# Kernel optimization log

Measured on AMD Instinct MI355X. Metric: run time of the kernel, lower is better.

The kernel has to match this reference:

```python
"""Hybrid bidirectional encoder layer: parallel multi-scale pooling mixer and 2-D neighbourhood attention, merged by sigmoid gates, followed by a squared-ReLU MLP.

Inputs:
  x_prompt (BATCH, SEQ, D_MODEL)
  x_sample (DEC_BATCH, DEC_SEQ, D_MODEL)
  per-layer weights stacked along a leading DEPTH axis.
Outputs: (y_prompt (BATCH, SEQ, D_MODEL), y_sample (DEC_BATCH, DEC_SEQ, D_MODEL)).
"""
import jax, jax.numpy as jnp
from jax import lax
import numpy as np

D_MODEL = 1024
BATCH = 8
SEQ = 8192
DEPTH = 1
DEC_BATCH = 8
DEC_SEQ = 2048

GRID_W = 64
POOL_WIDTH = D_MODEL // 2
POOL_GROUPS = 4
POOL_GROUP_W = POOL_WIDTH // POOL_GROUPS
POOL_WINDOWS = (2, 4, 8, 16)
NA_HEADS = 8
NA_HEAD_DIM = 64
NA_WIDTH = NA_HEADS * NA_HEAD_DIM
NA_ROWS_MAX = 8
NA_COLS = 16
NA_KEY_COLS = 2 * NA_COLS
N_COL_BLOCKS = GRID_W // NA_COLS
D_FF = 4 * D_MODEL
N_BRANCH = 2
IN_WIDTH = POOL_WIDTH + 3 * NA_WIDTH + N_BRANCH * D_MODEL
RMS_EPS = 1e-6
NEG_INF = -1e30


def _rmsnorm(x, g):
    xf = x.astype(jnp.float32)
    var = jnp.mean(xf * xf, axis=-1, keepdims=True)
    return (xf * lax.rsqrt(var + RMS_EPS) * g.astype(jnp.float32)).astype(x.dtype)


def _multiscale_pool(p, w_grp, scale):
    """p: (B,S,POOL_WIDTH). Group g: centred mean over POOL_WINDOWS[g] positions minus the token,
    then per-group linear map and per-channel scale."""
    b, s, _ = p.shape
    pf = p.astype(jnp.float32)
    csum = jnp.concatenate([jnp.zeros((b, 1, POOL_WIDTH), jnp.float32), jnp.cumsum(pf, axis=1)], axis=1)
    t = np.arange(s)
    outs = []
    for g, w in enumerate(POOL_WINDOWS):
        lo = np.clip(t - w // 2, 0, s)
        hi = np.clip(t + w // 2, 0, s)
        cnt = jnp.asarray(hi - lo, jnp.float32)[None, :, None]
        sl = slice(g * POOL_GROUP_W, (g + 1) * POOL_GROUP_W)
        cg = csum[..., sl]
        mean = (jnp.take(cg, jnp.asarray(hi), axis=1) - jnp.take(cg, jnp.asarray(lo), axis=1)) / cnt
        outs.append(mean - pf[..., sl])
    pooled = jnp.stack(outs, axis=2).astype(p.dtype)
    mixed = jnp.einsum('bsgc,gcd->bsgd', pooled, w_grp).reshape(b, s, POOL_WIDTH)
    return mixed * scale


def _na_tables(rows):
    """Static index tables for the clamped min(8,ROWS) x 16 neighbourhood."""
    kr = min(NA_ROWS_MAX, rows)
    r = np.arange(rows)
    rs = np.clip(r - kr // 2, 0, rows - kr)
    row_idx = rs[:, None] + np.arange(kr)[None, :]
    dr = row_idx - r[:, None]
    c0 = np.arange(N_COL_BLOCKS) * NA_COLS
    kcs = np.clip(c0 - NA_COLS // 2, 0, GRID_W - NA_KEY_COLS)
    col_idx = kcs[:, None] + np.arange(NA_KEY_COLS)[None, :]
    qcol = c0[:, None] + np.arange(NA_COLS)[None, :]
    cs = np.clip(qcol - NA_COLS // 2, 0, GRID_W - NA_COLS)
    kc = col_idx[:, None, :]
    dc = kc - qcol[:, :, None]
    col_valid = (kc >= cs[..., None]) & (kc < cs[..., None] + NA_COLS)
    return kr, row_idx, dr, col_idx, dc, col_valid


def _neighbourhood_attention(q, k, v, rpb):
    """q,k,v: (B,S,NA_WIDTH) on a (ROWS, GRID_W) grid; rpb: (H, 2*NA_ROWS_MAX-1, 2*NA_COLS-1)."""
    b, s, _ = q.shape
    rows = s // GRID_W
    kr, row_idx, dr, col_idx, dc, col_valid = _na_tables(rows)
    dr_i = jnp.asarray(dr + NA_ROWS_MAX - 1)[:, None, None, :, None]
    dc_i = jnp.asarray(np.clip(dc + NA_COLS - 1, 0, 2 * NA_COLS - 2))[None, :, :, None, :]
    bias = rpb.astype(jnp.float32)[:, dr_i, dc_i]
    bias = jnp.where(jnp.asarray(col_valid)[None, None, :, :, None, :], bias, NEG_INF)
    row_idx_j = jnp.asarray(row_idx)
    col_idx_j = jnp.asarray(col_idx)
    scale = NA_HEAD_DIM ** -0.5
    grid = (b, rows, GRID_W, NA_HEADS, NA_HEAD_DIM)

    def one(args):
        qe, ke, ve = args
        qb = qe.reshape(rows, N_COL_BLOCKS, NA_COLS, NA_HEADS, NA_HEAD_DIM)
        kb = ke[row_idx_j][:, :, col_idx_j]
        vb = ve[row_idx_j][:, :, col_idx_j]
        sc = jnp.einsum('rnqhd,rinjhd->hrnqij', qb, kb,
                        preferred_element_type=jnp.float32) * scale + bias
        sh = sc.shape
        pr = jax.nn.softmax(sc.reshape(sh[:4] + (kr * NA_KEY_COLS,)), axis=-1).reshape(sh)
        o = jnp.einsum('hrnqij,rinjhd->rnqhd', pr.astype(ve.dtype), vb)
        return o.reshape(s, NA_WIDTH)

    return lax.map(one, (q.reshape(grid), k.reshape(grid), v.reshape(grid)))


def _layer(x, norm_mix, w_in, b_gate, w_pool_grp, pool_scale, w_pool_proj, rpb,
           w_na_proj, w_out, norm_mlp, w_ff1, w_ff2):
    xn = _rmsnorm(x, norm_mix)
    z = xn @ w_in
    o1 = POOL_WIDTH
    o2 = o1 + NA_WIDTH
    o3 = o2 + NA_WIDTH
    o4 = o3 + NA_WIDTH
    p, q, k, v, g = z[..., :o1], z[..., o1:o2], z[..., o2:o3], z[..., o3:o4], z[..., o4:]
    gates = jax.nn.sigmoid(g + b_gate)
    g_pool, g_na = gates[..., :D_MODEL], gates[..., D_MODEL:]
    pool_out = _multiscale_pool(p, w_pool_grp, pool_scale) @ w_pool_proj
    na_out = _neighbourhood_attention(q, k, v, rpb) @ w_na_proj
    x = x + (g_pool * pool_out + g_na * na_out) @ w_out
    xn = _rmsnorm(x, norm_mlp)
    hid = jnp.square(jax.nn.relu(xn @ w_ff1))
    return x + hid @ w_ff2


def _trunk(x, norm_mix, w_in, b_gate, w_pool_grp, pool_scale, w_pool_proj, rpb,
           w_na_proj, w_out, norm_mlp, w_ff1, w_ff2, norm_final):
    for l in range(DEPTH):
        x = _layer(x, norm_mix[l], w_in[l], b_gate[l], w_pool_grp[l], pool_scale[l],
                   w_pool_proj[l], rpb[l], w_na_proj[l], w_out[l], norm_mlp[l],
                   w_ff1[l], w_ff2[l])
    return _rmsnorm(x, norm_final)


def setup_inputs(seed: int = 0) -> dict:
    key = jax.random.key(seed)
    ks = jax.random.split(key, 16)
    f32 = jnp.float32
    nrm = lambda k, shape, s: jax.random.normal(k, shape, f32) * s
    return {
        "x_prompt": nrm(ks[0], (BATCH, SEQ, D_MODEL), 1.0),
        "x_sample": nrm(ks[1], (DEC_BATCH, DEC_SEQ, D_MODEL), 1.0),
        "norm_mix": 1.0 + nrm(ks[2], (DEPTH, D_MODEL), 0.02),
        "w_in": nrm(ks[3], (DEPTH, D_MODEL, IN_WIDTH), D_MODEL ** -0.5),
        "b_gate": nrm(ks[4], (DEPTH, N_BRANCH * D_MODEL), 0.1),
        "w_pool_grp": nrm(ks[5], (DEPTH, POOL_GROUPS, POOL_GROUP_W, POOL_GROUP_W), POOL_GROUP_W ** -0.5),
        "pool_scale": 1.0 + nrm(ks[6], (DEPTH, POOL_WIDTH), 0.02),
        "w_pool_proj": nrm(ks[7], (DEPTH, POOL_WIDTH, D_MODEL), POOL_WIDTH ** -0.5),
        "rpb": nrm(ks[8], (DEPTH, NA_HEADS, 2 * NA_ROWS_MAX - 1, 2 * NA_COLS - 1), 0.1),
        "w_na_proj": nrm(ks[9], (DEPTH, NA_WIDTH, D_MODEL), NA_WIDTH ** -0.5),
        "w_out": nrm(ks[10], (DEPTH, D_MODEL, D_MODEL), D_MODEL ** -0.5),
        "norm_mlp": 1.0 + nrm(ks[11], (DEPTH, D_MODEL), 0.02),
        "w_ff1": nrm(ks[12], (DEPTH, D_MODEL, D_FF), D_MODEL ** -0.5),
        "w_ff2": nrm(ks[13], (DEPTH, D_FF, D_MODEL), D_FF ** -0.5),
        "norm_final": 1.0 + nrm(ks[14], (D_MODEL,), 0.02),
    }


def reference(x_prompt, x_sample, norm_mix, w_in, b_gate, w_pool_grp, pool_scale, w_pool_proj,
              rpb, w_na_proj, w_out, norm_mlp, w_ff1, w_ff2, norm_final):
    y_prompt = _trunk(x_prompt, norm_mix, w_in, b_gate, w_pool_grp, pool_scale, w_pool_proj, rpb,
                      w_na_proj, w_out, norm_mlp, w_ff1, w_ff2, norm_final)
    y_sample = _trunk(x_sample, norm_mix, w_in, b_gate, w_pool_grp, pool_scale, w_pool_proj, rpb,
                      w_na_proj, w_out, norm_mlp, w_ff1, w_ff2, norm_final)
    return (y_prompt, y_sample)
```

## Files before the change

### kernel.hip

```cpp
#include <hip/hip_runtime.h>
#include <hip/hip_cooperative_groups.h>
#include <cstdio>
#include <cstdint>
namespace cg = cooperative_groups;
namespace pg8 {
#define PG8_LAS __attribute__((address_space(3)))
typedef unsigned short bf16_t;
typedef short bf16x8 __attribute__((ext_vector_type(8)));
typedef float f32x4 __attribute__((ext_vector_type(4)));
typedef unsigned u32x4 __attribute__((ext_vector_type(4)));
constexpr int BM = 256, BK = 64, HALF = 128, HTB = HALF * BK * 2  , STAGE_BYTES = 8 * HTB, NXCD = 8, WGM = 8;

__host__ __device__ __forceinline__ int lds_byte(int r, int c) { const int st = (r >> 4) * 2 + (c >> 5), rr = r & 15, cc = c & 31, ob = rr * 64 + cc * 2; return st * 1024 + (ob ^ (((ob >> 9) & 1) << 5)); }
__host__ __device__ __forceinline__ void stage_rc(int b, int& R, int& C) { const int st = b / 1024, sb = b % 1024, swz = sb ^ (((sb >> 9) & 1) << 5); R = (st >> 1) * 16 + swz / 64; C = (st & 1) * 32 + (swz % 64) / 2; }
__host__ __device__ __forceinline__ int perm32(int rho) { const int n = rho >> 4, i = rho & 15; return 8 * (i >> 2) + 4 * n + (i & 3); }

struct Unit { int pm, pn; };
struct Gemm { const bf16_t* A; const bf16_t* Bt; int M, N, K; };

struct StaticOrder {
    int nM, nN, nwg, G, c;
    __host__ __device__ void init(int M, int N, int G_, int c_) { nM = M / BM; nN = N / BM; nwg = nM * nN; G = G_; c = c_; }
    __host__ __device__ bool next(int i, Unit& u) const {
        const long L = (long)i * G + c; if (L >= nwg) return false;
        int wgid = (int)L; { const int q = nwg / NXCD, r = nwg % NXCD, xcd = wgid % NXCD, off = wgid / NXCD; wgid = (xcd < r ? xcd * (q + 1) : r * (q + 1) + (xcd - r) * q) + off; }
        const int nig = WGM * nN, gid = wgid / nig, fm = gid * WGM, gsz = (nM - fm) < WGM ? (nM - fm) : WGM;
        u.pm = fm + ((wgid % nig) % gsz); u.pn = (wgid % nig) / gsz; return true;
    }
    __device__ __forceinline__ void a_ready(const Unit&) const {}
    __device__ __forceinline__ void done(const Unit&) const {}
};

__device__ __forceinline__ unsigned cvt_pk_bf16(float lo, float hi) { unsigned r; asm volatile("v_cvt_pk_bf16_f32 %0, %1, %2" : "=v"(r) : "v"(lo), "v"(hi)); return r; }
typedef float f32x2 __attribute__((ext_vector_type(2)));
__device__ __forceinline__ float bf_lo(unsigned w) { return __uint_as_float(w << 16); }
__device__ __forceinline__ float bf_hi(unsigned w) { return __uint_as_float(w & 0xffff0000u); }
__device__ __forceinline__ float sigmoidf_fast(float x) { return __builtin_amdgcn_rcpf(1.0f + __builtin_amdgcn_exp2f(-1.4426950408889634f * x)); }
__device__ __forceinline__ u32x4 pack8(const f32x4 v0, const f32x4 v1) { u32x4 w; w.x = cvt_pk_bf16(v0[0], v0[1]); w.y = cvt_pk_bf16(v0[2], v0[3]); w.z = cvt_pk_bf16(v1[0], v1[1]); w.w = cvt_pk_bf16(v1[2], v1[3]); return w; }
__device__ __forceinline__ void unpack8(const u32x4 w, f32x4& v0, f32x4& v1) { v0 = (f32x4){bf_lo(w.x), bf_hi(w.x), bf_lo(w.y), bf_hi(w.y)}; v1 = (f32x4){bf_lo(w.z), bf_hi(w.z), bf_lo(w.w), bf_hi(w.w)}; }

struct EpiZ {
    static constexpr bool PERM = true, AFTER_DRAIN = false;
    bf16_t* ZP; bf16_t* GT; const float* bgate;
    __device__ __forceinline__ void operator()(const f32x4 (&acc)[2][2][4][2], const Unit& u, int wr, int wc, int fr, int fq) const {
        const int row0 = u.pm * BM + wr * 64 + fr; const bool gate = u.pn >= 8;
        const int col0 = (u.pn & 7) * BM + wc * 32 + 8 * fq;
        bf16_t* base = gate ? GT : ZP;
        f32x4 bv[2][2];
#pragma unroll
        for (int bj = 0; bj < 2; ++bj)
#pragma unroll
            for (int n = 0; n < 2; ++n) bv[bj][n] = gate ? *(const f32x4*)(bgate + col0 + bj * HALF + 4 * n) : (f32x4){0.f, 0.f, 0.f, 0.f};
#pragma unroll
        for (int ai = 0; ai < 2; ++ai)
#pragma unroll
            for (int m = 0; m < 4; ++m) { bf16_t* rowp = base + (size_t)(row0 + ai * HALF + m * 16) * 2048 + col0;
#pragma unroll
                for (int bj = 0; bj < 2; ++bj) { f32x4 v0 = acc[ai][bj][m][0], v1 = acc[ai][bj][m][1];
                    if (gate) { v0 += bv[bj][0]; v1 += bv[bj][1];
#pragma unroll
                        for (int e = 0; e < 4; ++e) { v0[e] = sigmoidf_fast(v0[e]); v1[e] = sigmoidf_fast(v1[e]); } }
                    *(u32x4*)(rowp + bj * HALF) = pack8(v0, v1); } }
    }
};
template <bool ADD> struct EpiMix {
    static constexpr bool PERM = true, AFTER_DRAIN = false;
    bf16_t* MIX; const bf16_t* GT; int gcol0;
    __device__ __forceinline__ void operator()(const f32x4 (&acc)[2][2][4][2], const Unit& u, int wr, int wc, int fr, int fq) const {
        const int row0 = u.pm * BM + wr * 64 + fr; const int col0 = u.pn * BM + wc * 32 + 8 * fq;
#pragma unroll
        for (int ai = 0; ai < 2; ++ai)
#pragma unroll
            for (int m = 0; m < 4; ++m) { const size_t row = (size_t)(row0 + ai * HALF + m * 16);
#pragma unroll
                for (int bj = 0; bj < 2; ++bj) {
                    const u32x4 gw = *(const u32x4*)(GT + row * 2048 + gcol0 + col0 + bj * HALF);
                    f32x4 g0, g1; unpack8(gw, g0, g1);
                    f32x4 v0 = acc[ai][bj][m][0] * g0, v1 = acc[ai][bj][m][1] * g1;
                    bf16_t* op = MIX + row * 1024 + col0 + bj * HALF;
                    if (ADD) { const u32x4 ow = *(const u32x4*)op; f32x4 o0, o1; unpack8(ow, o0, o1); v0 += o0; v1 += o1; }
                    *(u32x4*)op = pack8(v0, v1); } }
    }
};
template <bool FINAL> struct EpiRes {
    static constexpr bool PERM = true, AFTER_DRAIN = false;
    const float* xa; const float* xb; int msplit;
    float* X1; bf16_t* X1G; const float* gmlp; float* SS;
    __device__ __forceinline__ void operator()(const f32x4 (&acc)[2][2][4][2], const Unit& u, int wr, int wc, int fr, int fq) const {
        const int row0 = u.pm * BM + wr * 64 + fr; const int col0 = u.pn * BM + wc * 32 + 8 * fq;
        const float* xs = (u.pm * BM < msplit) ? xa : xb - (size_t)msplit * 1024;
        f32x4 gv[2][2];
        if (!FINAL) {
#pragma unroll
            for (int bj = 0; bj < 2; ++bj)
#pragma unroll
                for (int n = 0; n < 2; ++n) gv[bj][n] = *(const f32x4*)(gmlp + col0 + bj * HALF + 4 * n);
        }
#pragma unroll
        for (int ai = 0; ai < 2; ++ai)
#pragma unroll
            for (int m = 0; m < 4; ++m) { const size_t row = (size_t)(row0 + ai * HALF + m * 16); float ss = 0.f;
#pragma unroll
                for (int bj = 0; bj < 2; ++bj) { const size_t off = row * 1024 + col0 + bj * HALF;
                    const f32x4 x0 = *(const f32x4*)(xs + off), x1 = *(const f32x4*)(xs + off + 4);
                    const f32x4 v0 = acc[ai][bj][m][0] + x0, v1 = acc[ai][bj][m][1] + x1;
                    *(f32x4*)(X1 + off) = v0; *(f32x4*)(X1 + off + 4) = v1;
                    ss += (v0[0] * v0[0] + v0[1] * v0[1]) + (v0[2] * v0[2] + v0[3] * v0[3]) + (v1[0] * v1[0] + v1[1] * v1[1]) + (v1[2] * v1[2] + v1[3] * v1[3]);
                    if (!FINAL) *(u32x4*)(X1G + off) = pack8(v0 * gv[bj][0], v1 * gv[bj][1]); }
                ss += __shfl_xor(ss, 16); ss += __shfl_xor(ss, 32);
                if (fq == 0) atomicAdd(SS + row, ss); }
    }
};
struct EpiHid {
    static constexpr bool PERM = true, AFTER_DRAIN = false;
    bf16_t* HID; const float* SS; float eps;
// ... 90 lines not shown
            PG8_LDA(At, 0, 1); PG8_STAGE(PG8_SA(0, 0), a2, voffA);
            PG8_BAR; PG8_WAIT_L(0); PG8_MMA(1, 0, At, B0); PG8_BAR; PG8_SCHED;
            PG8_STAGE(PG8_SB(0, 1), b2 + hstep, voffB);
            PG8_WAIT_V(6); PG8_BAR; PG8_MMA(1, 1, At, B1); PG8_BAR;
            PG8_LDB(B0, 1, 0); PG8_SCHED; PG8_LDA(At, 1, 0); PG8_STAGE(PG8_SA(0, 1), a2 + hstep, voffA);
            PG8_WAIT_L(8); PG8_BAR; PG8_WAIT_L(0); PG8_MMA(0, 0, At, B0); PG8_BAR; PG8_SCHED;
            PG8_LDB(B1, 1, 1); PG8_STAGE(PG8_SB(1, 0), b3, voffB);
            PG8_BAR; PG8_WAIT_L(0); PG8_MMA(0, 1, At, B1); PG8_BAR;
            PG8_LDA(At, 1, 1); PG8_STAGE(PG8_SA(1, 0), a3, voffA);
            PG8_BAR; PG8_WAIT_L(0); PG8_MMA(1, 0, At, B0); PG8_BAR; PG8_SCHED;
            PG8_STAGE(PG8_SB(1, 1), b3 + hstep, voffB);
            PG8_WAIT_V(6); PG8_BAR; PG8_MMA(1, 1, At, B1); PG8_BAR;
            }
        }
        if constexpr (ALIGN_EPI) { if (wr == 0) PG8_BAR; }
        if constexpr (!Epi::AFTER_DRAIN) { E(acc, cur, wr, wc, fr, fq); S.done(cur); }
        if (!has_next) break;
#pragma unroll
        for (int a = 0; a < 2; ++a)
#pragma unroll
            for (int b = 0; b < 2; ++b)
#pragma unroll
                for (int m = 0; m < 4; ++m)
#pragma unroll
                    for (int n = 0; n < 2; ++n) acc[a][b][m][n] = (f32x4){0.f, 0.f, 0.f, 0.f};
        cur = nxt; cA = nA; cB = nB; ++ui;
        if constexpr (ALIGN_EPI) { if (wr == 1) PG8_BAR; }
    }
    PG8_WAIT_V(0);
    if constexpr (!ALIGN_EPI) { if (wr == 0) PG8_BAR; }
    PG8_BAR;
    if constexpr (Epi::AFTER_DRAIN) { E.fused(acc, cur, wr, wc, fr, fq, lds, wid, lane); S.done(cur); }
#undef PG8_SA
#undef PG8_SB
#undef PG8_STAGE
#undef PG8_LDA
#undef PG8_LDB
#undef PG8_MMA
#undef PG8_WAIT_V
#undef PG8_WAIT_L
#undef PG8_BAR
#undef PG8_SCHED
}
}

constexpr int D = 1024, MP = 8 * 8192, MS = 8 * 2048, M = MP + MS, FF = 4096, NZ = 4096, PW = 512, NAW = 512;
constexpr float RMS_EPS = 1e-6f;
constexpr size_t MiB = 1u << 20;
constexpr size_t WS_WIN = 0, WS_WPP = 8 * MiB, WS_WNA = 9 * MiB, WS_WOUT = 10 * MiB, WS_WFF1 = 12 * MiB, WS_WFF2 = 20 * MiB;
constexpr size_t WS_SS1 = 28 * MiB, WS_SS2 = 29 * MiB;
constexpr size_t WS_XN = 32 * MiB;
constexpr size_t WS_POOLED = WS_XN, WS_ATTN = WS_XN + (size_t)M * 512 * 2;
constexpr size_t WS_ZP = 192 * MiB;
constexpr size_t WS_GT = 512 * MiB;
constexpr size_t WS_HID = WS_ZP;
constexpr size_t WS_END = 832 * MiB;
static_assert(WS_XN + (size_t)M * 1024 * 2 <= WS_ZP && WS_ZP + (size_t)M * 2048 * 2 <= WS_GT && WS_GT + (size_t)M * 2048 * 2 <= WS_END && WS_HID + (size_t)M * 4096 * 2 <= WS_END, "ws map");

constexpr int NWAVES = 8, LDS_BYTES = 147456;
#define LAS __attribute__((address_space(3)))
typedef unsigned short bf16;
typedef unsigned v4u __attribute__((ext_vector_type(4)));
typedef unsigned v2u __attribute__((ext_vector_type(2)));
typedef float f32x4 __attribute__((ext_vector_type(4)));
typedef short bf16x8 __attribute__((ext_vector_type(8)));
typedef short s16x4 __attribute__((ext_vector_type(4)));
#define LDS_WAIT() asm volatile("s_waitcnt lgkmcnt(0)" ::: "memory")
__device__ __forceinline__ unsigned f2bf(float f) { unsigned u = __builtin_bit_cast(unsigned, f); return (u + 0x7fffu + ((u >> 16) & 1u)) >> 16; }
__device__ __forceinline__ unsigned pk2(float lo, float hi) { return f2bf(lo) | (f2bf(hi) << 16); }
__device__ __forceinline__ float wave_sum(float v) {
#pragma unroll
    for (int o = 1; o < 64; o <<= 1) v += __shfl_xor(v, o);
    return v;
}

struct Args { const float* in[15]; float* out; unsigned char* ws; };

__device__ __forceinline__ void p0_transpose_item(const float* W, int K, int N, bf16* WT, LAS float* scr, int item, int lane) {
    const int nblk = N / 32, kb = item / nblk, nb = item % nblk, k0 = 64 * kb, n0 = 32 * nb;
#pragma unroll 8
    for (int i = 0; i < 32; ++i) { const int kk = 2 * i + (lane >> 5); scr[kk * 33 + (lane & 31)] = W[(size_t)(k0 + kk) * N + n0 + (lane & 31)]; }
    LDS_WAIT(); asm volatile("" ::: "memory");
    const int c = lane & 7;
#pragma unroll
    for (int j = 0; j < 4; ++j) { const int n = (lane >> 3) + 8 * j; const LAS float* s = scr + (8 * c) * 33 + n;
        v4u o; o.x = pk2(s[0 * 33], s[1 * 33]); o.y = pk2(s[2 * 33], s[3 * 33]); o.z = pk2(s[4 * 33], s[5 * 33]); o.w = pk2(s[6 * 33], s[7 * 33]);
        *(v4u*)(WT + (size_t)(n0 + n) * K + k0 + 8 * c) = o; }
    LDS_WAIT(); asm volatile("" ::: "memory");
}

__device__ __forceinline__ void p0_prologue(const Args& a, LAS unsigned char* lds, int gw, int NGW, int wave, int lane) {
    unsigned char* ws = a.ws;
    LAS float* scr = (LAS float*)(lds + wave * 16384);
    constexpr int I_IN = (D / 64) * (NZ / 32), I_NA = (NAW / 64) * (D / 32), I_OUT = (D / 64) * (D / 32), I_F1 = (D / 64) * (FF / 32), I_F2 = (FF / 64) * (D / 32);
    constexpr int NITEMS = I_IN + I_NA + I_OUT + I_F1 + I_F2;
    for (int it = gw; it < NITEMS; it += NGW) {
        int r = it;
        if (r < I_IN) { p0_transpose_item(a.in[3], D, NZ, (bf16*)(ws + WS_WIN), scr, r, lane); continue; } r -= I_IN;
        if (r < I_NA) { p0_transpose_item(a.in[9], NAW, D, (bf16*)(ws + WS_WNA), scr, r, lane); continue; } r -= I_NA;
        if (r < I_OUT) { p0_transpose_item(a.in[10], D, D, (bf16*)(ws + WS_WOUT), scr, r, lane); continue; } r -= I_OUT;
        if (r < I_F1) { p0_transpose_item(a.in[12], D, FF, (bf16*)(ws + WS_WFF1), scr, r, lane); continue; } r -= I_F1;
        p0_transpose_item(a.in[13], FF, D, (bf16*)(ws + WS_WFF2), scr, r, lane);
    }
    {
        const float* wg = a.in[5]; const float* sc = a.in[6]; const float* wp = a.in[7]; bf16* WPP = (bf16*)(ws + WS_WPP);
        for (int it = NGW - 1 - gw; it < 64 * 16; it += NGW) {
            const int cc = it >> 4, nb = it & 15, g = cc >> 4, c0 = (cc & 15) * 8, n = nb * 64 + lane;
            float acc[8];
#pragma unroll
            for (int j = 0; j < 8; ++j) acc[j] = 0.f;
            for (int d = 0; d < 128; ++d) {
                const float pv = wp[(size_t)(g * 128 + d) * D + n] * sc[g * 128 + d];
#pragma unroll
                for (int j = 0; j < 8; ++j) acc[j] += wg[(size_t)(g * 128 + c0 + j) * 128 + d] * pv;
            }
            v4u o; o.x = pk2(acc[0], acc[1]); o.y = pk2(acc[2], acc[3]); o.z = pk2(acc[4], acc[5]); o.w = pk2(acc[6], acc[7]);
            *(v4u*)(WPP + (size_t)n * PW + g * 128 + c0) = o;
        }
    }
    {
        float* ss1 = (float*)(ws + WS_SS1); float* ss2 = (float*)(ws + WS_SS2);
        for (int i = gw * 64 + lane; i < M; i += NGW * 64) { ss1[i] = 0.f; ss2[i] = 0.f; }
    }
    {
        const float* gm = a.in[2]; bf16* XN = (bf16*)(ws + WS_XN);
        f32x4 gv[4];
#pragma unroll
        for (int j = 0; j < 4; ++j) gv[j] = ((const f32x4*)gm)[lane + 64 * j];
        for (int m = gw; m < M; m += NGW) {
            const float* xrow = (m < MP) ? a.in[0] + (size_t)m * D : a.in[1] + (size_t)(m - MP) * D;
            const f32x4* xr = (const f32x4*)xrow + lane;
            f32x4 v[4]; float s = 0.f;
#pragma unroll
            for (int j = 0; j < 4; ++j) { v[j] = xr[64 * j]; s += (v[j].x * v[j].x + v[j].y * v[j].y) + (v[j].z * v[j].z + v[j].w * v[j].w); }
            const float rstd = 1.0f / sqrtf(wave_sum(s) * (1.f / D) + RMS_EPS);
            unsigned long long* o8 = (unsigned long long*)(XN + (size_t)m * D) + lane;
#pragma unroll
            for (int j = 0; j < 4; ++j) { const f32x4 w = v[j] * rstd * gv[j]; o8[64 * j] = (unsigned long long)pk2(w.x, w.y) | ((unsigned long long)pk2(w.z, w.w) << 32); }
        }
    }
}

__device__ __forceinline__ void p2_pool(const bf16* ZP, bf16* POOLED, int gw, int NGW, int lane) {
    const int half_w = 1 << (lane >> 4);
    const int per = (M + NGW - 1) / NGW;
    const int m0 = gw * per, m1 = (m0 + per < M) ? m0 + per : M;
    for (int m = m0; m < m1; ++m) {
        int t, S; size_t base;
        if (m < MP) { t = m & 8191; S = 8192; base = (size_t)(m - t); } else { const int mm = m - MP; t = mm & 2047; S = 2048; base = (size_t)(m - t); }
        const int lo = (t - half_w > 0) ? t - half_w : 0, hi = (t + half_w < S) ? t + half_w : S;
        float s[8];
#pragma unroll
        for (int e = 0; e < 8; ++e) s[e] = 0.f;
        float self[8];
#pragma unroll
        for (int j = -8; j < 8; ++j) {
            const int tt = t + j;
            if (tt >= lo && tt < hi) {
                const v4u w = *(const v4u*)(ZP + (base + tt) * 2048 + lane * 8);
                s[0] += pg8::bf_lo(w.x); s[1] += pg8::bf_hi(w.x); s[2] += pg8::bf_lo(w.y); s[3] += pg8::bf_hi(w.y);
                s[4] += pg8::bf_lo(w.z); s[5] += pg8::bf_hi(w.z); s[6] += pg8::bf_lo(w.w); s[7] += pg8::bf_hi(w.w);
            }
        }
        { const v4u w = *(const v4u*)(ZP + (size_t)m * 2048 + lane * 8);
          self[0] = pg8::bf_lo(w.x); self[1] = pg8::bf_hi(w.x); self[2] = pg8::bf_lo(w.y); self[3] = pg8::bf_hi(w.y);
          self[4] = pg8::bf_lo(w.z); self[5] = pg8::bf_hi(w.z); self[6] = pg8::bf_lo(w.w); self[7] = pg8::bf_hi(w.w); }
        const float inv = 1.0f / (float)(hi - lo);
        v4u o; o.x = pk2(s[0] * inv - self[0], s[1] * inv - self[1]); o.y = pk2(s[2] * inv - self[2], s[3] * inv - self[3]);
        o.z = pk2(s[4] * inv - self[4], s[5] * inv - self[5]); o.w = pk2(s[6] * inv - self[6], s[7] * inv - self[7]);
        *(v4u*)(POOLED + (size_t)m * PW + lane * 8) = o;
    }
}

constexpr int VSTRIDE = 160;
constexpr int VCHUNK_BYTES = 64 * VSTRIDE;
constexpr int RPB_OFF = 8 * VCHUNK_BYTES;
__device__ __forceinline__ void p2_natten(const bf16* ZP, bf16* ATTN, const float* rpb, LAS unsigned char* lds, int blk, int G, int tid, int wave, int lane) {
    LAS float* rp = (LAS float*)(lds + RPB_OFF);
    for (int i = tid; i < 8 * 15 * 31; i += NWAVES * 64) rp[i] = rpb[i] * 1.4426950408889634f;
    __syncthreads();
    const int h = wave, l15 = lane & 15, g = lane >> 4;
    LAS unsigned char* vs = lds + wave * VCHUNK_BYTES;
    const LAS float* rph = rp + h * 15 * 31;
    constexpr int NUNITS = 8 * 4 * 128 + 8 * 4 * 32;
    const int per = (NUNITS + G - 1) / G;
    const int u0 = blk * per, u1 = (u0 + per < NUNITS) ? u0 + per : NUNITS;
    const float C2 = 0.125f * 1.4426950408889634f;
    for (int u = u0; u < u1; ++u) {
        int seqbase, n, r, rows;
        if (u < 4096) { seqbase = (u >> 9) * 8192; const int rem = u & 511; n = rem >> 7; r = rem & 127; rows = 128; }
        else { const int v = u - 4096; seqbase = MP + (v >> 7) * 2048; const int rem = v & 127; n = rem >> 5; r = rem & 31; rows = 32; }
        int rs = r - 4; rs = rs < 0 ? 0 : rs; rs = rs > rows - 8 ? rows - 8 : rs;
        int kcs = 16 * n - 8; kcs = kcs < 0 ? 0 : kcs; kcs = kcs > 32 ? 32 : kcs;
        const bf16* qrow = ZP + (size_t)(seqbase + r * 64 + 16 * n + l15) * 2048 + 512 + h * 64 + 8 * g;
        const bf16x8 q0 = *(const bf16x8*)qrow, q1 = *(const bf16x8*)(qrow + 32);
        f32x4 s[16];
        const bf16* kbase = ZP + (size_t)(seqbase + rs * 64 + kcs + l15) * 2048 + 1024 + h * 64 + 8 * g;
#pragma unroll
        for (int T = 0; T < 16; ++T) {
            const bf16* krow = kbase + (size_t)((T >> 1) * 64 + (T & 1) * 16) * 2048;
            const bf16x8 k0 = *(const bf16x8*)krow, k1 = *(const bf16x8*)(krow + 32);
            f32x4 z = {0.f, 0.f, 0.f, 0.f};
            z = __builtin_amdgcn_mfma_f32_16x16x32_bf16(k0, q0, z, 0, 0, 0);
            s[T] = __builtin_amdgcn_mfma_f32_16x16x32_bf16(k1, q1, z, 0, 0, 0);
        }
        const int qc = 16 * n + l15; int cs = qc - 8; cs = cs < 0 ? 0 : cs; cs = cs > 48 ? 48 : cs;
        float mx = -3.0e38f;
#pragma unroll
        for (int T = 0; T < 16; ++T) {
            const int dri = rs + (T >> 1) - r + 7;
#pragma unroll
            for (int i = 0; i < 4; ++i) {
                const int kc = kcs + (T & 1) * 16 + 4 * g + i;
                int dci = kc - qc + 15; dci = dci < 0 ? 0 : dci; dci = dci > 30 ? 30 : dci;
                const bool valid = (kc >= cs) && (kc < cs + 16);
                const float v = valid ? s[T][i] * C2 + rph[dri * 31 + dci] : -3.0e38f;
                s[T][i] = v; mx = fmaxf(mx, v);
            }
        }
        mx = fmaxf(mx, __shfl_xor(mx, 16)); mx = fmaxf(mx, __shfl_xor(mx, 32));
        float sum = 0.f;
#pragma unroll
        for (int T = 0; T < 16; ++T)
#pragma unroll
            for (int i = 0; i < 4; ++i) { const float p = __builtin_amdgcn_exp2f(s[T][i] - mx); s[T][i] = p; sum += p; }
        sum += __shfl_xor(sum, 16); sum += __shfl_xor(sum, 32);
        const float inv = 1.0f / sum;
        f32x4 o[4];
#pragma unroll
        for (int dt = 0; dt < 4; ++dt) o[dt] = (f32x4){0.f, 0.f, 0.f, 0.f};
        const bf16* vbase = ZP + (size_t)(seqbase + rs * 64 + kcs) * 2048 + 1536 + h * 64;
#pragma unroll
        for (int c = 0; c < 4; ++c) {
            v4u vr[8];
#pragma unroll
            for (int it = 0; it < 8; ++it) { const int piece = it * 64 + lane, kl = piece >> 3, dch = piece & 7;
                vr[it] = *(const v4u*)(vbase + (size_t)((2 * c + (kl >> 5)) * 64 + (kl & 31)) * 2048 + dch * 8); }
            asm volatile("" ::: "memory");
#pragma unroll
            for (int it = 0; it < 8; ++it) { const int piece = it * 64 + lane, kl = piece >> 3, dch = piece & 7;
                *(LAS v4u*)(vs + kl * VSTRIDE + dch * 16) = vr[it]; }
            LDS_WAIT(); asm volatile("" ::: "memory");
#pragma unroll
            for (int kb2 = 0; kb2 < 2; ++kb2) {
                const int kb = 2 * c + kb2;
                bf16x8 pf; { const unsigned w0 = pg8::cvt_pk_bf16(s[2 * kb][0], s[2 * kb][1]), w1 = pg8::cvt_pk_bf16(s[2 * kb][2], s[2 * kb][3]), w2 = pg8::cvt_pk_bf16(s[2 * kb + 1][0], s[2 * kb + 1][1]), w3 = pg8::cvt_pk_bf16(s[2 * kb + 1][2], s[2 * kb + 1][3]);
                    v4u pw = {w0, w1, w2, w3}; pf = __builtin_bit_cast(bf16x8, pw); }
#pragma unroll
                for (int dt = 0; dt < 4; ++dt) {
                    const LAS unsigned char* ap = vs + (kb2 * 32 + 4 * g + (l15 >> 2)) * VSTRIDE + (16 * dt + 4 * (l15 & 3)) * 2;
                    const s16x4 lo = __builtin_bit_cast(s16x4, __builtin_amdgcn_ds_read_tr16_b64_v4i16((LAS s16x4*)ap));
                    const s16x4 hi = __builtin_bit_cast(s16x4, __builtin_amdgcn_ds_read_tr16_b64_v4i16((LAS s16x4*)(ap + 16 * VSTRIDE)));
                    const bf16x8 vf = {lo[0], lo[1], lo[2], lo[3], hi[0], hi[1], hi[2], hi[3]};
                    o[dt] = __builtin_amdgcn_mfma_f32_16x16x32_bf16(vf, pf, o[dt], 0, 0, 0);
                }
            }
            LDS_WAIT(); asm volatile("" ::: "memory");
        }
        bf16* orow = ATTN + (size_t)(seqbase + r * 64 + 16 * n + l15) * NAW + h * 64 + 4 * g;
#pragma unroll
        for (int dt = 0; dt < 4; ++dt) { v2u w; w.x = pg8::cvt_pk_bf16(o[dt][0] * inv, o[dt][1] * inv); w.y = pg8::cvt_pk_bf16(o[dt][2] * inv, o[dt][3] * inv); *(v2u*)(orow + 16 * dt) = w; }
    }
}

__device__ __forceinline__ void p8_final(float* out, const float* SS2, const float* gf, int gw, int NGW, int lane) {
    f32x4 gv[4];
#pragma unroll
    for (int j = 0; j < 4; ++j) gv[j] = ((const f32x4*)gf)[lane + 64 * j];
    for (int m = gw; m < M; m += NGW) {
        const float rstd = 1.0f / sqrtf(SS2[m] * (1.f / D) + RMS_EPS);
        f32x4* yr = (f32x4*)(out + (size_t)m * D) + lane;
        f32x4 v[4];
#pragma unroll
        for (int j = 0; j < 4; ++j) v[j] = yr[64 * j];
#pragma unroll
        for (int j = 0; j < 4; ++j) yr[64 * j] = v[j] * rstd * gv[j];
    }
}

__global__ void __launch_bounds__(NWAVES * 64, 2) fwd_megakernel(Args args) {
    extern __shared__ __attribute__((aligned(16))) unsigned char lds_raw[];
    cg::grid_group grid = cg::this_grid();
    LAS unsigned char* lds = (LAS unsigned char*)lds_raw;
    const int tid = threadIdx.x, lane = tid & 63, wave = __builtin_amdgcn_readfirstlane(tid >> 6);
    const int G = gridDim.x, blk = blockIdx.x;
    const int gw = blk * NWAVES + wave, NGW = G * NWAVES;
    unsigned char* ws = args.ws;
    bf16* XN = (bf16*)(ws + WS_XN); bf16* ZP = (bf16*)(ws + WS_ZP); bf16* GT = (bf16*)(ws + WS_GT);
    bf16* POOLED = (bf16*)(ws + WS_POOLED); bf16* ATTN = (bf16*)(ws + WS_ATTN); bf16* MIX = (bf16*)(ws + WS_ZP);
    bf16* X1G = (bf16*)(ws + WS_XN); bf16* HID = (bf16*)(ws + WS_HID);
    float* SS1 = (float*)(ws + WS_SS1); float* SS2 = (float*)(ws + WS_SS2);

    p0_prologue(args, lds, gw, NGW, wave, lane);
    grid.sync();
    { pg8::Gemm g{XN, (const bf16*)(ws + WS_WIN), M, NZ, D}; pg8::StaticOrder S; S.init(M, NZ, G, blk);
      pg8::EpiZ E{ZP, GT, args.in[4]};
      pg8::gemm_phase<pg8::EpiZ, pg8::StaticOrder, true, true>(lds, g, S, E); }
    grid.sync();
    p2_pool(ZP, POOLED, gw, NGW, lane);
    p2_natten(ZP, ATTN, args.in[8], lds, blk, G, tid, wave, lane);
    grid.sync();
    { pg8::Gemm g{POOLED, (const bf16*)(ws + WS_WPP), M, D, PW}; pg8::StaticOrder S; S.init(M, D, G, blk);
      pg8::EpiMix<false> E{MIX, GT, 0};
      pg8::gemm_phase<pg8::EpiMix<false>, pg8::StaticOrder, true, true>(lds, g, S, E); }
    grid.sync();
    { pg8::Gemm g{ATTN, (const bf16*)(ws + WS_WNA), M, D, NAW}; pg8::StaticOrder S; S.init(M, D, G, blk);
      pg8::EpiMix<true> E{MIX, GT, 1024};
      pg8::gemm_phase<pg8::EpiMix<true>, pg8::StaticOrder, true, true>(lds, g, S, E); }
    grid.sync();
    { pg8::Gemm g{MIX, (const bf16*)(ws + WS_WOUT), M, D, D}; pg8::StaticOrder S; S.init(M, D, G, blk);
      pg8::EpiRes<false> E{args.in[0], args.in[1], MP, args.out, X1G, args.in[11], SS1};
      pg8::gemm_phase<pg8::EpiRes<false>, pg8::StaticOrder, true, true>(lds, g, S, E); }
    grid.sync();
    { pg8::Gemm g{X1G, (const bf16*)(ws + WS_WFF1), M, FF, D}; pg8::StaticOrder S; S.init(M, FF, G, blk);
      pg8::EpiHid E{HID, SS1, RMS_EPS};
      pg8::gemm_phase<pg8::EpiHid, pg8::StaticOrder, true, true>(lds, g, S, E); }
    grid.sync();
    { pg8::Gemm g{HID, (const bf16*)(ws + WS_WFF2), M, D, FF}; pg8::StaticOrder S; S.init(M, D, G, blk);
      pg8::EpiRes<true> E{args.out, args.out, M, args.out, nullptr, nullptr, SS2};
      pg8::gemm_phase<pg8::EpiRes<true>, pg8::StaticOrder, true, true>(lds, g, S, E); }
    grid.sync();
    p8_final(args.out, SS2, args.in[14], gw, NGW, lane);
}

extern "C" void kernel_launch(void* const* d_in, const int* in_sizes, int n_in, void* d_out, int out_size, void* d_ws, size_t ws_size, hipStream_t stream) {
    static int grid_blocks = 0;
    if (!grid_blocks) {
        if (n_in != 15 || out_size != M * D || ws_size < WS_END) { fprintf(stderr, "kernel_launch: unexpected shapes (n_in %d out %d ws %zu)\n", n_in, out_size, ws_size); grid_blocks = -1; return; }
        int dev = 0, cus = 0, per_cu = 0;
        (void)hipGetDevice(&dev);
        (void)hipDeviceGetAttribute(&cus, hipDeviceAttributeMultiprocessorCount, dev);
        (void)hipFuncSetAttribute((const void*)fwd_megakernel, hipFuncAttributeMaxDynamicSharedMemorySize, LDS_BYTES);
        (void)hipOccupancyMaxActiveBlocksPerMultiprocessor(&per_cu, (const void*)fwd_megakernel, NWAVES * 64, LDS_BYTES);
        if (per_cu < 1) per_cu = 1;
        grid_blocks = cus * per_cu;
    }
    if (grid_blocks < 0) return;
    Args a{};
    for (int i = 0; i < 15; ++i) a.in[i] = (const float*)d_in[i];
    a.out = (float*)d_out; a.ws = (unsigned char*)d_ws;
    void* kargs[] = {&a};
    hipError_t e = hipLaunchCooperativeKernel((const void*)fwd_megakernel, dim3(grid_blocks), dim3(NWAVES * 64), kargs, LDS_BYTES, stream);
    if (e != hipSuccess) fprintf(stderr, "cooperative launch failed: %s (grid %d)\n", hipGetErrorString(e), grid_blocks);
}
```

Before: 3.389 ms.

## Write head-major Q/K/V and compact pool buffer; block natten over row quads

The input-projection epilogue now writes the pooling slice into a compact 512-wide buffer and Q/K/V into head-major [which][head][token][64] arrays instead of a single 2048-wide interleaved row. Neighbourhood attention processes four query rows per unit, streaming key rows once with online softmax and double-buffered K/V prefetch, so K/V loads are shared across overlapping windows. Pooling uses a sliding-window running sum over 8-token chunks per group instead of re-summing up to 16 neighbours per token. This cuts redundant global reads and strided access, at the cost of more registers per lane and extra online-softmax rescaling.

```diff
diff --git a/kernel.hip b/kernel.hip
--- a/kernel.hip
+++ b/kernel.hip
@@ -41,26 +41,31 @@
 
 struct EpiZ {
     static constexpr bool PERM = true, AFTER_DRAIN = false;
-    bf16_t* ZP; bf16_t* GT; const float* bgate;
+    bf16_t* PB; bf16_t* QKV; bf16_t* GT; const float* bgate;
     __device__ __forceinline__ void operator()(const f32x4 (&acc)[2][2][4][2], const Unit& u, int wr, int wc, int fr, int fq) const {
+        constexpr size_t MTOK = 81920;
         const int row0 = u.pm * BM + wr * 64 + fr; const bool gate = u.pn >= 8;
-        const int col0 = (u.pn & 7) * BM + wc * 32 + 8 * fq;
-        bf16_t* base = gate ? GT : ZP;
         f32x4 bv[2][2];
+        const int gcol0 = (u.pn & 7) * BM + wc * 32 + 8 * fq;
 #pragma unroll
         for (int bj = 0; bj < 2; ++bj)
 #pragma unroll
-            for (int n = 0; n < 2; ++n) bv[bj][n] = gate ? *(const f32x4*)(bgate + col0 + bj * HALF + 4 * n) : (f32x4){0.f, 0.f, 0.f, 0.f};
+            for (int n = 0; n < 2; ++n) bv[bj][n] = gate ? *(const f32x4*)(bgate + gcol0 + bj * HALF + 4 * n) : (f32x4){0.f, 0.f, 0.f, 0.f};
+        bf16_t* base; size_t rstride, bjstep;
+        if (gate) { base = GT + gcol0; rstride = 2048; bjstep = HALF; }
+        else if (u.pn < 2) { base = PB + u.pn * BM + wc * 32 + 8 * fq; rstride = 512; bjstep = HALF; }
+        else { const int which = (u.pn - 2) >> 1, cw = ((u.pn - 2) & 1) * BM + wc * 32 + 8 * fq;
+            base = QKV + (size_t)which * MTOK * 512 + (size_t)(cw >> 6) * MTOK * 64 + (cw & 63); rstride = 64; bjstep = 2 * MTOK * 64; }
 #pragma unroll
         for (int ai = 0; ai < 2; ++ai)
 #pragma unroll
-            for (int m = 0; m < 4; ++m) { bf16_t* rowp = base + (size_t)(row0 + ai * HALF + m * 16) * 2048 + col0;
+            for (int m = 0; m < 4; ++m) { bf16_t* rowp = base + (size_t)(row0 + ai * HALF + m * 16) * rstride;
 #pragma unroll
                 for (int bj = 0; bj < 2; ++bj) { f32x4 v0 = acc[ai][bj][m][0], v1 = acc[ai][bj][m][1];
                     if (gate) { v0 += bv[bj][0]; v1 += bv[bj][1];
 #pragma unroll
                         for (int e = 0; e < 4; ++e) { v0[e] = sigmoidf_fast(v0[e]); v1[e] = sigmoidf_fast(v1[e]); } }
-                    *(u32x4*)(rowp + bj * HALF) = pack8(v0, v1); } }
+                    *(u32x4*)(rowp + bj * bjstep) = pack8(v0, v1); } }
     }
 };
 template <bool ADD> struct EpiMix {
@@ -257,6 +262,7 @@
 constexpr size_t WS_XN = 32 * MiB;
 constexpr size_t WS_POOLED = WS_XN, WS_ATTN = WS_XN + (size_t)M * 512 * 2;
 constexpr size_t WS_ZP = 192 * MiB;
+constexpr size_t WS_QH = WS_ZP + (size_t)M * 512 * 2;
 constexpr size_t WS_GT = 512 * MiB;
 constexpr size_t WS_HID = WS_ZP;
 constexpr size_t WS_END = 832 * MiB;
@@ -346,125 +352,138 @@
     }
 }
 
-__device__ __forceinline__ void p2_pool(const bf16* ZP, bf16* POOLED, int gw, int NGW, int lane) {
-    const int half_w = 1 << (lane >> 4);
-    const int per = (M + NGW - 1) / NGW;
-    const int m0 = gw * per, m1 = (m0 + per < M) ? m0 + per : M;
-    for (int m = m0; m < m1; ++m) {
-        int t, S; size_t base;
-        if (m < MP) { t = m & 8191; S = 8192; base = (size_t)(m - t); } else { const int mm = m - MP; t = mm & 2047; S = 2048; base = (size_t)(m - t); }
-        const int lo = (t - half_w > 0) ? t - half_w : 0, hi = (t + half_w < S) ? t + half_w : S;
-        float s[8];
-#pragma unroll
-        for (int e = 0; e < 8; ++e) s[e] = 0.f;
-        float self[8];
-#pragma unroll
-        for (int j = -8; j < 8; ++j) {
-            const int tt = t + j;
-            if (tt >= lo && tt < hi) {
-                const v4u w = *(const v4u*)(ZP + (base + tt) * 2048 + lane * 8);
-                s[0] += pg8::bf_lo(w.x); s[1] += pg8::bf_hi(w.x); s[2] += pg8::bf_lo(w.y); s[3] += pg8::bf_hi(w.y);
-                s[4] += pg8::bf_lo(w.z); s[5] += pg8::bf_hi(w.z); s[6] += pg8::bf_lo(w.w); s[7] += pg8::bf_hi(w.w);
-            }
-        }
-        { const v4u w = *(const v4u*)(ZP + (size_t)m * 2048 + lane * 8);
-          self[0] = pg8::bf_lo(w.x); self[1] = pg8::bf_hi(w.x); self[2] = pg8::bf_lo(w.y); self[3] = pg8::bf_hi(w.y);
-          self[4] = pg8::bf_lo(w.z); self[5] = pg8::bf_hi(w.z); self[6] = pg8::bf_lo(w.w); self[7] = pg8::bf_hi(w.w); }
+template <int HW> __device__ __forceinline__ void pool_chunk(const bf16* PB, bf16* POOLED, int m0, int t0, int S, int ch) {
+    constexpr int NR = 8 + 2 * HW;
+    v4u w[NR];
+#pragma unroll
+    for (int k = 0; k < NR; ++k) { const int tt = t0 - HW + k; w[k] = (v4u){0u, 0u, 0u, 0u};
+        if (tt >= 0 && tt < S) w[k] = *(const v4u*)(PB + (size_t)(m0 - HW + k) * PW + ch); }
+    float s[8];
+#pragma unroll
+    for (int e = 0; e < 8; ++e) s[e] = 0.f;
+#pragma unroll
+    for (int k = 0; k < 2 * HW; ++k) { s[0] += pg8::bf_lo(w[k].x); s[1] += pg8::bf_hi(w[k].x); s[2] += pg8::bf_lo(w[k].y); s[3] += pg8::bf_hi(w[k].y);
+        s[4] += pg8::bf_lo(w[k].z); s[5] += pg8::bf_hi(w[k].z); s[6] += pg8::bf_lo(w[k].w); s[7] += pg8::bf_hi(w[k].w); }
+#pragma unroll
+    for (int i = 0; i < 8; ++i) {
+        const int t = t0 + i; const int lo = (t - HW > 0) ? t - HW : 0, hi = (t + HW < S) ? t + HW : S;
         const float inv = 1.0f / (float)(hi - lo);
-        v4u o; o.x = pk2(s[0] * inv - self[0], s[1] * inv - self[1]); o.y = pk2(s[2] * inv - self[2], s[3] * inv - self[3]);
-        o.z = pk2(s[4] * inv - self[4], s[5] * inv - self[5]); o.w = pk2(s[6] * inv - self[6], s[7] * inv - self[7]);
-        *(v4u*)(POOLED + (size_t)m * PW + lane * 8) = o;
+        const v4u sf = w[i + HW];
+        v4u o; o.x = pk2(s[0] * inv - pg8::bf_lo(sf.x), s[1] * inv - pg8::bf_hi(sf.x)); o.y = pk2(s[2] * inv - pg8::bf_lo(sf.y), s[3] * inv - pg8::bf_hi(sf.y));
+        o.z = pk2(s[4] * inv - pg8::bf_lo(sf.z), s[5] * inv - pg8::bf_hi(sf.z)); o.w = pk2(s[6] * inv - pg8::bf_lo(sf.w), s[7] * inv - pg8::bf_hi(sf.w));
+        *(v4u*)(POOLED + (size_t)(m0 + i) * PW + ch) = o;
+        if (i < 7) { const v4u a = w[i + 2 * HW], b = w[i];
+            s[0] += pg8::bf_lo(a.x) - pg8::bf_lo(b.x); s[1] += pg8::bf_hi(a.x) - pg8::bf_hi(b.x); s[2] += pg8::bf_lo(a.y) - pg8::bf_lo(b.y); s[3] += pg8::bf_hi(a.y) - pg8::bf_hi(b.y);
+            s[4] += pg8::bf_lo(a.z) - pg8::bf_lo(b.z); s[5] += pg8::bf_hi(a.z) - pg8::bf_hi(b.z); s[6] += pg8::bf_lo(a.w) - pg8::bf_lo(b.w); s[7] += pg8::bf_hi(a.w) - pg8::bf_hi(b.w); }
+    }
+}
+__device__ __forceinline__ void p2_pool(const bf16* PB, bf16* POOLED, int gw, int NGW, int lane) {
+    constexpr int NCH = (M / 32) * 4;
+    for (int it = gw; it < NCH; it += NGW) {
+        const int c32 = it >> 2, gq = (it + (it >> 11)) & 3;
+        const int m0 = c32 * 32 + (lane >> 4) * 8, ch = gq * 128 + (lane & 15) * 8;
+        int t0, S; if (m0 < MP) { t0 = m0 & 8191; S = 8192; } else { t0 = (m0 - MP) & 2047; S = 2048; }
+        if (gq == 0) pool_chunk<1>(PB, POOLED, m0, t0, S, ch);
+        else if (gq == 1) pool_chunk<2>(PB, POOLED, m0, t0, S, ch);
+        else if (gq == 2) pool_chunk<4>(PB, POOLED, m0, t0, S, ch);
+        else pool_chunk<8>(PB, POOLED, m0, t0, S, ch);
     }
 }
 
 constexpr int VSTRIDE = 160;
-constexpr int VCHUNK_BYTES = 64 * VSTRIDE;
-constexpr int RPB_OFF = 8 * VCHUNK_BYTES;
-__device__ __forceinline__ void p2_natten(const bf16* ZP, bf16* ATTN, const float* rpb, LAS unsigned char* lds, int blk, int G, int tid, int wave, int lane) {
+constexpr int VBUF_BYTES = 32 * VSTRIDE;
+constexpr int RPB_OFF = 8 * VBUF_BYTES;
+__device__ __forceinline__ int na_rs(int r, int rows) { int rs = r - 4; rs = rs < 0 ? 0 : rs; return rs > rows - 8 ? rows - 8 : rs; }
+__device__ __forceinline__ void p2_natten(const bf16* QH, const bf16* KH, const bf16* VH, bf16* ATTN, const float* rpb, LAS unsigned char* lds, int blk, int G, int tid, int wave, int lane) {
     LAS float* rp = (LAS float*)(lds + RPB_OFF);
     for (int i = tid; i < 8 * 15 * 31; i += NWAVES * 64) rp[i] = rpb[i] * 1.4426950408889634f;
     __syncthreads();
     const int h = wave, l15 = lane & 15, g = lane >> 4;
-    LAS unsigned char* vs = lds + wave * VCHUNK_BYTES;
+    LAS unsigned char* vs = lds + wave * VBUF_BYTES;
     const LAS float* rph = rp + h * 15 * 31;
-    constexpr int NUNITS = 8 * 4 * 128 + 8 * 4 * 32;
+    const bf16* Qh = QH + (size_t)h * M * 64; const bf16* Kh = KH + (size_t)h * M * 64; const bf16* Vh = VH + (size_t)h * M * 64;
+    constexpr int NUNITS = 8 * 4 * 32 + 8 * 4 * 8;
     const int per = (NUNITS + G - 1) / G;
     const int u0 = blk * per, u1 = (u0 + per < NUNITS) ? u0 + per : NUNITS;
     const float C2 = 0.125f * 1.4426950408889634f;
+    const LAS unsigned char* trp = vs + (4 * g + (l15 >> 2)) * VSTRIDE + 8 * (l15 & 3);
     for (int u = u0; u < u1; ++u) {
-        int seqbase, n, r, rows;
-        if (u < 4096) { seqbase = (u >> 9) * 8192; const int rem = u & 511; n = rem >> 7; r = rem & 127; rows = 128; }
-        else { const int v = u - 4096; seqbase = MP + (v >> 7) * 2048; const int rem = v & 127; n = rem >> 5; r = rem & 31; rows = 32; }
-        int rs = r - 4; rs = rs < 0 ? 0 : rs; rs = rs > rows - 8 ? rows - 8 : rs;
+        int seqbase, n, r0, rows;
+        if (u < 1024) { seqbase = (u >> 7) * 8192; const int rem = u & 127; n = rem >> 5; r0 = (rem & 31) * 4; rows = 128; }
+        else { const int v = u - 1024; seqbase = MP + (v >> 5) * 2048; const int rem = v & 31; n = rem >> 3; r0 = (rem & 7) * 4; rows = 32; }
         int kcs = 16 * n - 8; kcs = kcs < 0 ? 0 : kcs; kcs = kcs > 32 ? 32 : kcs;
-        const bf16* qrow = ZP + (size_t)(seqbase + r * 64 + 16 * n + l15) * 2048 + 512 + h * 64 + 8 * g;
-        const bf16x8 q0 = *(const bf16x8*)qrow, q1 = *(const bf16x8*)(qrow + 32);
-        f32x4 s[16];
-        const bf16* kbase = ZP + (size_t)(seqbase + rs * 64 + kcs + l15) * 2048 + 1024 + h * 64 + 8 * g;
-#pragma unroll
-        for (int T = 0; T < 16; ++T) {
-            const bf16* krow = kbase + (size_t)((T >> 1) * 64 + (T & 1) * 16) * 2048;
-            const bf16x8 k0 = *(const bf16x8*)krow, k1 = *(const bf16x8*)(krow + 32);
-            f32x4 z = {0.f, 0.f, 0.f, 0.f};
-            z = __builtin_amdgcn_mfma_f32_16x16x32_bf16(k0, q0, z, 0, 0, 0);
-            s[T] = __builtin_amdgcn_mfma_f32_16x16x32_bf16(k1, q1, z, 0, 0, 0);
-        }
         const int qc = 16 * n + l15; int cs = qc - 8; cs = cs < 0 ? 0 : cs; cs = cs > 48 ? 48 : cs;
-        float mx = -3.0e38f;
-#pragma unroll
-        for (int T = 0; T < 16; ++T) {
-            const int dri = rs + (T >> 1) - r + 7;
-#pragma unroll
-            for (int i = 0; i < 4; ++i) {
-                const int kc = kcs + (T & 1) * 16 + 4 * g + i;
-                int dci = kc - qc + 15; dci = dci < 0 ? 0 : dci; dci = dci > 30 ? 30 : dci;
-                const bool valid = (kc >= cs) && (kc < cs + 16);
-                const float v = valid ? s[T][i] * C2 + rph[dri * 31 + dci] : -3.0e38f;
-                s[T][i] = v; mx = fmaxf(mx, v);
+        int dci[8]; unsigned vmask = 0u;
+#pragma unroll
+        for (int e = 0; e < 8; ++e) { const int kc = kcs + (e >> 2) * 16 + 4 * g + (e & 3); int d = kc - qc + 15; d = d < 0 ? 0 : d; d = d > 30 ? 30 : d; dci[e] = d;
+            if (kc >= cs && kc < cs + 16) vmask |= 1u << e; }
+        bf16x8 qf[4][2];
+#pragma unroll
+        for (int j = 0; j < 4; ++j) { const bf16* qrow = Qh + (size_t)(seqbase + (r0 + j) * 64 + 16 * n + l15) * 64 + 8 * g; qf[j][0] = *(const bf16x8*)qrow; qf[j][1] = *(const bf16x8*)(qrow + 32); }
+        f32x4 o[4][4]; float mrun[4], lrun[4];
+#pragma unroll
+        for (int j = 0; j < 4; ++j) { mrun[j] = -3.0e38f; lrun[j] = 0.f;
+#pragma unroll
+            for (int dt = 0; dt < 4; ++dt) o[j][dt] = (f32x4){0.f, 0.f, 0.f, 0.f}; }
+        const int kr_lo = na_rs(r0, rows), kr_hi = na_rs(r0 + 3, rows) + 7;
+        bf16x8 kn[2][2]; v4u vn[4];
+        { const size_t tok0 = (size_t)(seqbase + kr_lo * 64 + kcs);
+#pragma unroll
+          for (int th = 0; th < 2; ++th) { const bf16* krow = Kh + (tok0 + th * 16 + l15) * 64 + 8 * g; kn[th][0] = *(const bf16x8*)krow; kn[th][1] = *(const bf16x8*)(krow + 32); }
+#pragma unroll
+          for (int it = 0; it < 4; ++it) vn[it] = *(const v4u*)(Vh + tok0 * 64 + (it * 64 + lane) * 8); }
+        for (int kr = kr_lo; kr <= kr_hi; ++kr) {
+            bf16x8 kf[2][2];
+#pragma unroll
+            for (int th = 0; th < 2; ++th) { kf[th][0] = kn[th][0]; kf[th][1] = kn[th][1]; }
+#pragma unroll
+            for (int it = 0; it < 4; ++it) { const int piece = it * 64 + lane; *(LAS v4u*)(vs + (piece >> 3) * VSTRIDE + (piece & 7) * 16) = vn[it]; }
+            { const int krn = (kr < kr_hi) ? kr + 1 : kr; const size_t tok0 = (size_t)(seqbase + krn * 64 + kcs);
+#pragma unroll
+              for (int th = 0; th < 2; ++th) { const bf16* krow = Kh + (tok0 + th * 16 + l15) * 64 + 8 * g; kn[th][0] = *(const bf16x8*)krow; kn[th][1] = *(const bf16x8*)(krow + 32); }
+#pragma unroll
+              for (int it = 0; it < 4; ++it) vn[it] = *(const v4u*)(Vh + tok0 * 64 + (it * 64 + lane) * 8); }
+            LDS_WAIT(); asm volatile("" ::: "memory");
+            bf16x8 vf[4];
+#pragma unroll
+            for (int dt = 0; dt < 4; ++dt) {
+                const s16x4 lo = __builtin_bit_cast(s16x4, __builtin_amdgcn_ds_read_tr16_b64_v4i16((LAS s16x4*)(trp + 32 * dt)));
+                const s16x4 hi = __builtin_bit_cast(s16x4, __builtin_amdgcn_ds_read_tr16_b64_v4i16((LAS s16x4*)(trp + 32 * dt + 16 * VSTRIDE)));
+                vf[dt] = (bf16x8){lo[0], lo[1], lo[2], lo[3], hi[0], hi[1], hi[2], hi[3]};
+            }
+            LDS_WAIT(); asm volatile("" ::: "memory");
+#pragma unroll
+            for (int j = 0; j < 4; ++j) {
+                const int r = r0 + j, rsj = na_rs(r, rows);
+                if (kr >= rsj && kr <= rsj + 7) {
+                    f32x4 z = {0.f, 0.f, 0.f, 0.f};
+                    f32x4 s0 = __builtin_amdgcn_mfma_f32_16x16x32_bf16(kf[0][0], qf[j][0], z, 0, 0, 0); s0 = __builtin_amdgcn_mfma_f32_16x16x32_bf16(kf[0][1], qf[j][1], s0, 0, 0, 0);
+                    f32x4 s1 = __builtin_amdgcn_mfma_f32_16x16x32_bf16(kf[1][0], qf[j][0], z, 0, 0, 0); s1 = __builtin_amdgcn_mfma_f32_16x16x32_bf16(kf[1][1], qf[j][1], s1, 0, 0, 0);
+                    const LAS float* brow = rph + (kr - r + 7) * 31;
+                    float v[8]; float cmax = -3.0e38f;
+#pragma unroll
+                    for (int e = 0; e < 8; ++e) { const float sc = (e < 4 ? s0[e & 3] : s1[e & 3]) * C2 + brow[dci[e]]; v[e] = ((vmask >> e) & 1u) ? sc : -3.0e38f; cmax = fmaxf(cmax, v[e]); }
+                    cmax = fmaxf(cmax, __shfl_xor(cmax, 16)); cmax = fmaxf(cmax, __shfl_xor(cmax, 32));
+                    const float mnew = fmaxf(mrun[j], cmax), alpha = __builtin_amdgcn_exp2f(mrun[j] - mnew); mrun[j] = mnew;
+                    float ps = 0.f;
+#pragma unroll
+                    for (int e = 0; e < 8; ++e) { v[e] = __builtin_amdgcn_exp2f(v[e] - mnew); ps += v[e]; }
+                    lrun[j] = lrun[j] * alpha + ps;
+                    const v4u pw = {pg8::cvt_pk_bf16(v[0], v[1]), pg8::cvt_pk_bf16(v[2], v[3]), pg8::cvt_pk_bf16(v[4], v[5]), pg8::cvt_pk_bf16(v[6], v[7])};
+                    const bf16x8 pf = __builtin_bit_cast(bf16x8, pw);
+#pragma unroll
+                    for (int dt = 0; dt < 4; ++dt) o[j][dt] = __builtin_amdgcn_mfma_f32_16x16x32_bf16(vf[dt], pf, o[j][dt] * alpha, 0, 0, 0);
+                }
             }
         }
-        mx = fmaxf(mx, __shfl_xor(mx, 16)); mx = fmaxf(mx, __shfl_xor(mx, 32));
-        float sum = 0.f;
-#pragma unroll
-        for (int T = 0; T < 16; ++T)
-#pragma unroll
-            for (int i = 0; i < 4; ++i) { const float p = __builtin_amdgcn_exp2f(s[T][i] - mx); s[T][i] = p; sum += p; }
-        sum += __shfl_xor(sum, 16); sum += __shfl_xor(sum, 32);
-        const float inv = 1.0f / sum;
-        f32x4 o[4];
-#pragma unroll
-        for (int dt = 0; dt < 4; ++dt) o[dt] = (f32x4){0.f, 0.f, 0.f, 0.f};
-        const bf16* vbase = ZP + (size_t)(seqbase + rs * 64 + kcs) * 2048 + 1536 + h * 64;
-#pragma unroll
-        for (int c = 0; c < 4; ++c) {
-            v4u vr[8];
-#pragma unroll
-            for (int it = 0; it < 8; ++it) { const int piece = it * 64 + lane, kl = piece >> 3, dch = piece & 7;
-                vr[it] = *(const v4u*)(vbase + (size_t)((2 * c + (kl >> 5)) * 64 + (kl & 31)) * 2048 + dch * 8); }
-            asm volatile("" ::: "memory");
-#pragma unroll
-            for (int it = 0; it < 8; ++it) { const int piece = it * 64 + lane, kl = piece >> 3, dch = piece & 7;
-                *(LAS v4u*)(vs + kl * VSTRIDE + dch * 16) = vr[it]; }
-            LDS_WAIT(); asm volatile("" ::: "memory");
-#pragma unroll
-            for (int kb2 = 0; kb2 < 2; ++kb2) {
-                const int kb = 2 * c + kb2;
-                bf16x8 pf; { const unsigned w0 = pg8::cvt_pk_bf16(s[2 * kb][0], s[2 * kb][1]), w1 = pg8::cvt_pk_bf16(s[2 * kb][2], s[2 * kb][3]), w2 = pg8::cvt_pk_bf16(s[2 * kb + 1][0], s[2 * kb + 1][1]), w3 = pg8::cvt_pk_bf16(s[2 * kb + 1][2], s[2 * kb + 1][3]);
-                    v4u pw = {w0, w1, w2, w3}; pf = __builtin_bit_cast(bf16x8, pw); }
-#pragma unroll
-                for (int dt = 0; dt < 4; ++dt) {
-                    const LAS unsigned char* ap = vs + (kb2 * 32 + 4 * g + (l15 >> 2)) * VSTRIDE + (16 * dt + 4 * (l15 & 3)) * 2;
-                    const s16x4 lo = __builtin_bit_cast(s16x4, __builtin_amdgcn_ds_read_tr16_b64_v4i16((LAS s16x4*)ap));
-                    const s16x4 hi = __builtin_bit_cast(s16x4, __builtin_amdgcn_ds_read_tr16_b64_v4i16((LAS s16x4*)(ap + 16 * VSTRIDE)));
-                    const bf16x8 vf = {lo[0], lo[1], lo[2], lo[3], hi[0], hi[1], hi[2], hi[3]};
-                    o[dt] = __builtin_amdgcn_mfma_f32_16x16x32_bf16(vf, pf, o[dt], 0, 0, 0);
-                }
-            }
-            LDS_WAIT(); asm volatile("" ::: "memory");
+#pragma unroll
+        for (int j = 0; j < 4; ++j) {
+            float l = lrun[j]; l += __shfl_xor(l, 16); l += __shfl_xor(l, 32);
+            const float inv = 1.0f / l;
+            bf16* orow = ATTN + (size_t)(seqbase + (r0 + j) * 64 + 16 * n + l15) * NAW + h * 64 + 4 * g;
+#pragma unroll
+            for (int dt = 0; dt < 4; ++dt) { v2u w; w.x = pg8::cvt_pk_bf16(o[j][dt][0] * inv, o[j][dt][1] * inv); w.y = pg8::cvt_pk_bf16(o[j][dt][2] * inv, o[j][dt][3] * inv); *(v2u*)(orow + 16 * dt) = w; }
         }
-        bf16* orow = ATTN + (size_t)(seqbase + r * 64 + 16 * n + l15) * NAW + h * 64 + 4 * g;
-#pragma unroll
-        for (int dt = 0; dt < 4; ++dt) { v2u w; w.x = pg8::cvt_pk_bf16(o[dt][0] * inv, o[dt][1] * inv); w.y = pg8::cvt_pk_bf16(o[dt][2] * inv, o[dt][3] * inv); *(v2u*)(orow + 16 * dt) = w; }
     }
 }
 
@@ -491,7 +510,7 @@
     const int G = gridDim.x, blk = blockIdx.x;
     const int gw = blk * NWAVES + wave, NGW = G * NWAVES;
     unsigned char* ws = args.ws;
-    bf16* XN = (bf16*)(ws + WS_XN); bf16* ZP = (bf16*)(ws + WS_ZP); bf16* GT = (bf16*)(ws + WS_GT);
+    bf16* XN = (bf16*)(ws + WS_XN); bf16* ZP = (bf16*)(ws + WS_ZP); bf16* QH = (bf16*)(ws + WS_QH); bf16* GT = (bf16*)(ws + WS_GT);
     bf16* POOLED = (bf16*)(ws + WS_POOLED); bf16* ATTN = (bf16*)(ws + WS_ATTN); bf16* MIX = (bf16*)(ws + WS_ZP);
     bf16* X1G = (bf16*)(ws + WS_XN); bf16* HID = (bf16*)(ws + WS_HID);
     float* SS1 = (float*)(ws + WS_SS1); float* SS2 = (float*)(ws + WS_SS2);
@@ -499,11 +518,11 @@
     p0_prologue(args, lds, gw, NGW, wave, lane);
     grid.sync();
     { pg8::Gemm g{XN, (const bf16*)(ws + WS_WIN), M, NZ, D}; pg8::StaticOrder S; S.init(M, NZ, G, blk);
-      pg8::EpiZ E{ZP, GT, args.in[4]};
+      pg8::EpiZ E{ZP, QH, GT, args.in[4]};
       pg8::gemm_phase<pg8::EpiZ, pg8::StaticOrder, true, true>(lds, g, S, E); }
     grid.sync();
     p2_pool(ZP, POOLED, gw, NGW, lane);
-    p2_natten(ZP, ATTN, args.in[8], lds, blk, G, tid, wave, lane);
+    p2_natten(QH, QH + (size_t)M * 512, QH + (size_t)M * 1024, ATTN, args.in[8], lds, blk, G, tid, wave, lane);
     grid.sync();
     { pg8::Gemm g{POOLED, (const bf16*)(ws + WS_WPP), M, D, PW}; pg8::StaticOrder S; S.init(M, D, G, blk);
       pg8::EpiMix<false> E{MIX, GT, 0};
```

Result: faster. 2.953 ms (-12.9%).
